# Performance work log

Measured on AMD Instinct MI355X. Metric: run time of the kernel, lower is better.

## Reference

```python
"""Hybrid parallel-head-group layer for a chunk-causal streaming encoder.

Each layer: RMSNorm -> one combined input projection whose output columns are
partitioned between a forgetting-attention (FoX) head group and an mLSTM head group.
Each group also has its own SiLU gate path. After the mixers run, a per-head RMSNorm
is applied to each group, each group is multiplied by its gate, the groups are
concatenated, and one output projection feeds a residual add. A final RMSNorm follows
the trunk.

Inputs:  x (BATCH, SEQ, D_MODEL) float32, per-layer parameters stacked on a leading DEPTH axis.
Output:  (BATCH, SEQ, D_MODEL)
"""
import jax
import jax.numpy as jnp
from jax import lax
import numpy as np

D_MODEL = 2048
BATCH = 4
SEQ = 4096
DEPTH = 1

CHUNK = 64
Q_BLOCK = 128
NORM_EPS = 1e-6
NEG_INF = -1e30

FOX_HEADS = 8
FOX_HEAD_DIM = D_MODEL // (2 * FOX_HEADS)
FOX_WIDTH = FOX_HEADS * FOX_HEAD_DIM

MLSTM_HEADS = 8
MLSTM_V_DIM = D_MODEL // (2 * MLSTM_HEADS)
MLSTM_QK_DIM = MLSTM_V_DIM // 2
MLSTM_V_WIDTH = MLSTM_HEADS * MLSTM_V_DIM
MLSTM_QK_WIDTH = MLSTM_HEADS * MLSTM_QK_DIM
CONV_WIDTH = 4

MIX_WIDTH = FOX_WIDTH + MLSTM_V_WIDTH

IN_SIZES = (FOX_WIDTH, FOX_WIDTH, FOX_WIDTH, FOX_WIDTH, FOX_HEADS,
            MLSTM_QK_WIDTH, MLSTM_QK_WIDTH, MLSTM_V_WIDTH, MLSTM_V_WIDTH, MLSTM_V_WIDTH,
            MLSTM_HEADS, MLSTM_HEADS)
IN_COLS = sum(IN_SIZES)


def rms_norm(x, g):
    xf = x.astype(jnp.float32)
    y = xf * lax.rsqrt(jnp.mean(xf * xf, axis=-1, keepdims=True) + NORM_EPS)
    return (y * g.astype(jnp.float32)).astype(x.dtype)


def head_rms_norm(y, g):
    h, d = y.shape[1], y.shape[3]
    yf = y.astype(jnp.float32)
    yf = yf * lax.rsqrt(jnp.mean(yf * yf, axis=-1, keepdims=True) + NORM_EPS)
    return (yf * g.reshape(h, d)[None, :, None, :].astype(jnp.float32)).astype(y.dtype)


def to_heads(t, n_heads):
    b, s, w = t.shape
    return t.reshape(b, s, n_heads, w // n_heads).transpose(0, 2, 1, 3)


def from_heads(t):
    b, h, s, d = t.shape
    return t.transpose(0, 2, 1, 3).reshape(b, s, h * d)


def causal_dwconv(u, w, bias):
    s = u.shape[1]
    up = jnp.pad(u, ((0, 0), (CONV_WIDTH - 1, 0), (0, 0)))
    y = up[:, 0:s] * w[0]
    for j in range(1, CONV_WIDTH):
        y = y + up[:, j:j + s] * w[j]
    return y + bias


def fox_attention(q, k, v, f_pre):
    '''Forgetting attention. q, k, v: (B, H, S, d); f_pre: (B, H, S) float32 forget logits.
    logit[t, s] = q_t.k_s / sqrt(d) + sum_{s<j<=t} log sigmoid(f_pre[j]), for s <= t.'''
    b, h, s, d = q.shape
    cum_logf = jnp.cumsum(jax.nn.log_sigmoid(f_pre), axis=-1)
    scale = d ** -0.5
    kpos = jnp.arange(s)

    def block(i):
        start = i * Q_BLOCK
        qb = lax.dynamic_slice_in_dim(q, start, Q_BLOCK, axis=2)
        fq = lax.dynamic_slice_in_dim(cum_logf, start, Q_BLOCK, axis=2)
        logits = jnp.einsum('bhqd,bhkd->bhqk', qb, k).astype(jnp.float32) * scale
        logits = logits + fq[..., :, None] - cum_logf[..., None, :]
        qpos = start + jnp.arange(Q_BLOCK)
        mask = kpos[None, :] <= qpos[:, None]
        p = jax.nn.softmax(jnp.where(mask, logits, NEG_INF), axis=-1)
        return jnp.einsum('bhqk,bhkd->bhqd', p.astype(v.dtype), v)

    out = lax.map(block, jnp.arange(s // Q_BLOCK))
    return out.transpose(1, 2, 0, 3, 4).reshape(b, h, s, d)


def mlstm_chunkwise(q, k, v, i_pre, log_f):
    '''Stabilised mLSTM in chunkwise-parallel form (all float32).
    q, k: (B, H, S, dk) with k pre-scaled by dk^-0.5; v: (B, H, S, dv);
    i_pre: (B, H, S) exponential input gate logits; log_f: (B, H, S) log sigmoid forget gate.
    State per head: C (dv, dk), n (dk), running-max stabiliser m.'''
    b, h, s, dk = q.shape
    dv = v.shape[-1]
    nc = s // CHUNK

    def chunks(t):
        return jnp.moveaxis(t.reshape(b, h, nc, CHUNK, *t.shape[3:]), 2, 0)

    causal = jnp.tril(jnp.ones((CHUNK, CHUNK), dtype=bool))

    def body(carry, inp):
        c_prev, n_prev, m_prev = carry
        qc, kc, vc, ic, fc = inp
        bcum = jnp.cumsum(fc, axis=-1)
        dmat = bcum[..., :, None] - bcum[..., None, :] + ic[..., None, :]
        dmat = jnp.where(causal, dmat, NEG_INF)
        inter = bcum + m_prev[..., None]
        m_t = jnp.maximum(inter, jnp.max(dmat, axis=-1))
        w_intra = jnp.exp(dmat - m_t[..., None])
        w_inter = jnp.exp(inter - m_t)
        sc = jnp.einsum('bhtd,bhsd->bhts', qc, kc) * w_intra
        num = (jnp.einsum('bhts,bhsv->bhtv', sc, vc)
               + w_inter[..., None] * jnp.einsum('bhtd,bhvd->bhtv', qc, c_prev))
        den = jnp.sum(sc, axis=-1) + w_inter * jnp.einsum('bhtd,bhd->bht', qc, n_prev)
        h_t = num / jnp.maximum(jnp.abs(den), jnp.exp(-m_t))[..., None]
        b_last = bcum[..., -1]
        w_s = b_last[..., None] - bcum + ic
        m_new = jnp.maximum(b_last + m_prev, jnp.max(w_s, axis=-1))
        decay = jnp.exp(b_last + m_prev - m_new)
        w_s = jnp.exp(w_s - m_new[..., None])
        c_new = decay[..., None, None] * c_prev + jnp.einsum('bhs,bhsv,bhsd->bhvd', w_s, vc, kc)
        n_new = decay[..., None] * n_prev + jnp.einsum('bhs,bhsd->bhd', w_s, kc)
        return (c_new, n_new, m_new), h_t

    init = (jnp.zeros((b, h, dv, dk), jnp.float32),
            jnp.zeros((b, h, dk), jnp.float32),
            jnp.zeros((b, h), jnp.float32))
    _, hs = lax.scan(body, init, (chunks(q), chunks(k), chunks(v), chunks(i_pre), chunks(log_f)))
    return jnp.moveaxis(hs, 0, 2).reshape(b, h, s, dv)


def setup_inputs(seed: int = 0) -> dict:
    key = jax.random.key(seed)
    ks = jax.random.split(key, 13)
    f32 = jnp.float32
    nrm = jax.random.normal
    x = nrm(ks[0], (BATCH, SEQ, D_MODEL), f32)
    norm_w = 1.0 + 0.02 * nrm(ks[1], (DEPTH, D_MODEL), f32)
    w_in = nrm(ks[2], (DEPTH, D_MODEL, IN_COLS), f32) * D_MODEL ** -0.5
    fox_f_bias = jnp.linspace(2.0, 5.0, FOX_HEADS, dtype=f32)[None, :] + 0.1 * nrm(ks[3], (DEPTH, FOX_HEADS), f32)
    conv_w = nrm(ks[4], (DEPTH, CONV_WIDTH, 2 * MLSTM_QK_WIDTH), f32) * CONV_WIDTH ** -0.5
    conv_b = 0.01 * nrm(ks[5], (DEPTH, 2 * MLSTM_QK_WIDTH), f32)
    mlstm_i_bias = -3.0 + 0.1 * nrm(ks[6], (DEPTH, MLSTM_HEADS), f32)
    mlstm_f_bias = jnp.linspace(3.0, 6.0, MLSTM_HEADS, dtype=f32)[None, :] + 0.1 * nrm(ks[7], (DEPTH, MLSTM_HEADS), f32)
    fox_out_norm_w = 1.0 + 0.02 * nrm(ks[8], (DEPTH, FOX_WIDTH), f32)
    mlstm_out_norm_w = 1.0 + 0.02 * nrm(ks[9], (DEPTH, MLSTM_V_WIDTH), f32)
    w_out = nrm(ks[10], (DEPTH, MIX_WIDTH, D_MODEL), f32) * MIX_WIDTH ** -0.5
    final_norm_w = 1.0 + 0.02 * nrm(ks[11], (D_MODEL,), f32)
    return {'x': x, 'norm_w': norm_w, 'w_in': w_in, 'fox_f_bias': fox_f_bias,
            'conv_w': conv_w, 'conv_b': conv_b, 'mlstm_i_bias': mlstm_i_bias,
            'mlstm_f_bias': mlstm_f_bias, 'fox_out_norm_w': fox_out_norm_w,
            'mlstm_out_norm_w': mlstm_out_norm_w, 'w_out': w_out, 'final_norm_w': final_norm_w}


def reference(x, norm_w, w_in, fox_f_bias, conv_w, conv_b, mlstm_i_bias, mlstm_f_bias,
              fox_out_norm_w, mlstm_out_norm_w, w_out, final_norm_w):
    f32 = jnp.float32
    split_idx = [int(v) for v in np.cumsum(IN_SIZES)[:-1]]
    for l in range(DEPTH):
        h = rms_norm(x, norm_w[l])
        proj = jnp.einsum('bsd,de->bse', h, w_in[l])
        (fq, fk, fv, fz, ff, mq, mk, mv, mo, mz, mi, mf) = jnp.split(proj, split_idx, axis=-1)

        f_pre = (ff + fox_f_bias[l]).astype(f32).transpose(0, 2, 1)
        ya = fox_attention(to_heads(fq, FOX_HEADS), to_heads(fk, FOX_HEADS),
                           to_heads(fv, FOX_HEADS), f_pre)
        ya = from_heads(head_rms_norm(ya, fox_out_norm_w[l])) * jax.nn.silu(fz)

        qk = jax.nn.silu(causal_dwconv(jnp.concatenate([mq, mk], axis=-1), conv_w[l], conv_b[l]))
        q_m = to_heads(qk[..., :MLSTM_QK_WIDTH], MLSTM_HEADS).astype(f32)
        k_m = to_heads(qk[..., MLSTM_QK_WIDTH:], MLSTM_HEADS).astype(f32) * MLSTM_QK_DIM ** -0.5
        v_m = to_heads(mv, MLSTM_HEADS).astype(f32)
        i_pre = (mi + mlstm_i_bias[l]).astype(f32).transpose(0, 2, 1)
        log_f = jax.nn.log_sigmoid((mf + mlstm_f_bias[l]).astype(f32)).transpose(0, 2, 1)
        hb = mlstm_chunkwise(q_m, k_m, v_m, i_pre, log_f)
        hb = (hb * jax.nn.sigmoid(to_heads(mo, MLSTM_HEADS).astype(f32))).astype(x.dtype)
        yb = from_heads(head_rms_norm(hb, mlstm_out_norm_w[l])) * jax.nn.silu(mz)

        y = jnp.concatenate([ya, yb], axis=-1)
        x = x + jnp.einsum('bse,ed->bsd', y, w_out[l])
    return rms_norm(x, final_norm_w)
```

## Files before the change

### kernel.hip

```cpp
#include <hip/hip_runtime.h>
#include <hip/hip_cooperative_groups.h>
#include <cstdio>
#include <cstdint>
namespace cg = cooperative_groups;

constexpr int BATCH = 4, SEQ = 4096, DM = 2048, M_TOK = BATCH * SEQ;
constexpr int NH = 8, HD = 128, DK = 64, CHUNK = 64, NCHUNK = SEQ / CHUNK;
constexpr int IN_COLS = 8216, NMAIN = 8192, NGATE = 32;
constexpr float NORM_EPS = 1e-6f;
constexpr float LOG2E = 1.4426950408889634f;
constexpr float QSCALE = 0.08838834764831845f * 1.4426950408889634f;

constexpr size_t MiB = 1u << 20;
constexpr size_t WS_CTL = 0;
constexpr size_t WS_KNRM = 1 * MiB, WS_KSUF = 1 * MiB + 8192, WS_KBND = 1 * MiB + 16384;
constexpr size_t WS_GATE = 2 * MiB;
constexpr size_t WS_ROWSS = 4 * MiB;
constexpr size_t WS_WGT = 6 * MiB;
constexpr size_t WS_KBIAS = 7 * MiB;
constexpr size_t WS_MST = 9 * MiB;
constexpr size_t WS_NLOC = 10 * MiB;
constexpr size_t WS_NPREV = 11 * MiB;
constexpr size_t WS_GV = 12 * MiB;
constexpr size_t WS_WOUT = 16 * MiB;
// ... 72 lines not shown
    __host__ __device__ bool next(int i, Unit& u) const {
        const long L = (long)i * G + c; if (L >= nwg) return false;
        int wgid = (int)L; { const int q = nwg / NXCD, r = nwg % NXCD, xcd = wgid % NXCD, off = wgid / NXCD; wgid = (xcd < r ? xcd * (q + 1) : r * (q + 1) + (xcd - r) * q) + off; }
        const int nig = WGM * nN, gid = wgid / nig, fm = gid * WGM, gsz = (nM - fm) < WGM ? (nM - fm) : WGM;
        u.pm = fm + ((wgid % nig) % gsz); u.pn = (wgid % nig) / gsz; return true;
    }
    __device__ __forceinline__ void a_ready(const Unit&) const {}
    __device__ __forceinline__ void done(const Unit&) const {}
};

__device__ __forceinline__ unsigned cvt_pk_bf16(float lo, float hi) { return pk2(lo, hi); }

struct XcdColOrder {
    int nM, nN, G, c;
    __host__ __device__ void init(int M, int N, int G_, int c_) { nM = M / BM; nN = N / BM; G = G_; c = c_; }
    __host__ __device__ bool next(int i, Unit& u) const {
        const int x = c & 7, j = c >> 3, per = nN >> 3, rows = (G >> 3) / per;
        u.pn = x * per + j / rows; u.pm = i * rows + j % rows; return u.pm < nM;
    }
    __device__ __forceinline__ void a_ready(const Unit&) const {}
    __device__ __forceinline__ void done(const Unit&) const {}
};

#ifndef STORE_AUX
#define STORE_AUX 16
#endif
struct EpiProj {
    static constexpr bool PERM = true, AFTER_DRAIN = false;
    unsigned char* secbase; float qscale;
    __device__ __forceinline__ void operator()(const f32x4 (&acc)[2][2][4][2], const Unit& u, int wr, int wc, int fr, int fq) const {
        const int sec = u.pn >> 2, t4 = u.pn & 3;
        const int row0 = u.pm * BM + wr * 64 + fr;
        bf16_t* base = (bf16_t*)(secbase + (size_t)sec * (32u << 20));
        const __amdgpu_buffer_rsrc_t rs = __builtin_amdgcn_make_buffer_rsrc((void*)secbase, 0, (int)(256u << 20), 0x00020000);
        const float sc = sec == 0 ? qscale : 1.f;
        size_t rstride, bjstride, off0;
        if (sec < 3) {
            const int b = row0 >> 12, s0 = row0 & 4095;
            rstride = 128; bjstride = (size_t)4096 * 128; off0 = ((size_t)(b * 8 + t4 * 2) * 4096 + s0) * 128 + wc * 32 + 8 * fq;
        } else {
            rstride = 1024; bjstride = 128; off0 = (size_t)row0 * 1024 + t4 * 256 + wc * 32 + 8 * fq;
        }
#pragma unroll
        for (int ai = 0; ai < 2; ++ai)
#pragma unroll
            for (int m = 0; m < 4; ++m) { bf16_t* rowp = base + off0 + (size_t)(ai * HALF + m * 16) * rstride;
#pragma unroll
                for (int bj = 0; bj < 2; ++bj) { f32x4 v0 = acc[ai][bj][m][0] * sc, v1 = acc[ai][bj][m][1] * sc;
                    u32x4 w; w.x = cvt_pk_bf16(v0[0], v0[1]); w.y = cvt_pk_bf16(v0[2], v0[3]); w.z = cvt_pk_bf16(v1[0], v1[1]); w.w = cvt_pk_bf16(v1[2], v1[3]);
                    __builtin_amdgcn_raw_buffer_store_b128(w, rs, (int)((const unsigned char*)(rowp + bj * bjstride) - secbase), 0, STORE_AUX); } }
    }
};
struct EpiOut {
    static constexpr bool PERM = true, AFTER_DRAIN = false;
    bf16_t* delta;
    __device__ __forceinline__ void operator()(const f32x4 (&acc)[2][2][4][2], const Unit& u, int wr, int wc, int fr, int fq) const {
        const int row0 = u.pm * BM + wr * 64 + fr; bf16_t* base = delta + (size_t)row0 * 2048 + u.pn * BM + wc * 32 + 8 * fq;
#pragma unroll
        for (int ai = 0; ai < 2; ++ai)
#pragma unroll
            for (int m = 0; m < 4; ++m) { bf16_t* rowp = base + (size_t)(ai * HALF + m * 16) * 2048;
#pragma unroll
                for (int bj = 0; bj < 2; ++bj) { const f32x4 v0 = acc[ai][bj][m][0], v1 = acc[ai][bj][m][1];
                    u32x4 w; w.x = cvt_pk_bf16(v0[0], v0[1]); w.y = cvt_pk_bf16(v0[2], v0[3]); w.z = cvt_pk_bf16(v1[0], v1[1]); w.w = cvt_pk_bf16(v1[2], v1[3]);
                    *(u32x4*)(rowp + bj * HALF) = w; } }
    }
};

template <class Epi, class Sched, bool ALIGN_EPI = false, bool SP2 = false>
__device__ __forceinline__ void gemm_phase(PG8_LAS unsigned char* lds, const Gemm g, const Sched& S, const Epi& E) {
    const int tid = threadIdx.x, wid = __builtin_amdgcn_readfirstlane(tid >> 6), lane = tid & 63, wr = wid >> 2, wc = wid & 3, fr = lane & 15, fq = lane >> 4;
    const int K = g.K, nt = K / BK;
    unsigned voffA[2], voffB[2];
// ... 276 lines not shown
#pragma unroll
      for (int j = 0; j < 4; ++j) { g[2 * j] = wr[128 * j]; g[2 * j + 1] = wr[128 * j + 1]; } }
    ORow RA, RB;
    int m = gw; orow_load(RA, x, delta, m < M_TOK ? m : M_TOK - 1, lane);
    for (; m < M_TOK; m += 2 * NGW) {
        const int mb = m + NGW, mc = m + 2 * NGW;
        orow_load(RB, x, delta, mb < M_TOK ? mb : M_TOK - 1, lane); __builtin_amdgcn_sched_barrier(0);
        orow_store(RA, g, a.out, m, lane); __builtin_amdgcn_sched_barrier(0);
        orow_load(RA, x, delta, mc < M_TOK ? mc : M_TOK - 1, lane); __builtin_amdgcn_sched_barrier(0);
        if (mb < M_TOK) orow_store(RB, g, a.out, mb, lane);
        __builtin_amdgcn_sched_barrier(0);
    }
}

namespace fox {
typedef short bf16x8 __attribute__((ext_vector_type(8)));
typedef short s16x4 __attribute__((ext_vector_type(4)));
typedef float f32x16 __attribute__((ext_vector_type(16)));
typedef unsigned u32x4 __attribute__((ext_vector_type(4)));
typedef LAS char* lptr;
constexpr int D = 128, NW = 8, QBLK = 32, KVBLK = 64, QB = NW * QBLK;
constexpr int SHM_V = KVBLK * D * 2, SHM_K = KVBLK * D * 2;
constexpr int OFF_V = 0, OFF_K = 2 * SHM_V, OFF_WS = 2 * SHM_V + 2 * SHM_K, OFF_KB = OFF_WS + NW * 64 * 4, OFF_VOTE = OFF_KB + 2 * 1024, LDS_NEED = OFF_VOTE + 64;
constexpr float THR2 = 11.5f;
#define KSWZ(row, colB) ((row) * 256 + ((colB) ^ (((row) & 7) << 4)))
#define SBAR() __builtin_amdgcn_sched_barrier(0)
__device__ __forceinline__ int v_st(int k, int c) { const int kk = (k & ~0xC) | ((k & 4) << 1) | ((k & 8) >> 1); return ((kk >> 3) * 4 + (c >> 5)) * 512 + ((kk & 7) * 32 + (c & 31)) * 2; }
__device__ __forceinline__ int v_rd_base(int lane) { return ((lane & 3) << 3) | (((lane >> 2) & 3) << 6) | (((lane >> 4) & 1) << 5) | (((lane >> 5) & 1) << 8); }
constexpr int v_rd_off(int d0, int ks, int half) { return d0 * 512 + ks * 4096 + half * 2048; }
__device__ __forceinline__ int crow(int r, int hi) { return (r & 3) + 8 * (r >> 2) + 4 * hi; }
__device__ __forceinline__ unsigned cvtpk(float lo, float hi) { return pk2(lo, hi); }
__device__ __forceinline__ void mask_tile(f32x16& p0, f32x16& p1, int dq) {
    const float NEG = -__builtin_inff();
#pragma unroll
    for (int r = 0; r < 16; ++r) { const int c = (r & 3) + 8 * (r >> 2);
        if (dq - c < 0) p0[r] = NEG;
        if (dq - c - 32 < 0) p1[r] = NEG; }
}
__device__ __forceinline__ void partialSM(f32x16& p0, f32x16& p1, float& m_reg, float& mn, float& alpha) {
    float pmax = p0[0];
#pragma unroll
    for (int r = 1; r < 16; ++r) pmax = fmaxf(pmax, p0[r]);
#pragma unroll
    for (int r = 0; r < 16; ++r) pmax = fmaxf(pmax, p1[r]);
    { auto rr = __builtin_amdgcn_permlane32_swap(__float_as_uint(pmax), __float_as_uint(pmax), false, false);
      pmax = fmaxf(__uint_as_float(rr[0]), __uint_as_float(rr[1])); }
// ... 38 lines not shown
        p0 = __builtin_amdgcn_mfma_f32_32x32x16_bf16(b0, qr[d0], p0, 0, 0, 0);
        p1 = __builtin_amdgcn_mfma_f32_32x32x16_bf16(b1, qr[d0], p1, 0, 0, 0); }
    { lptr a = lds + OFF_KB + KB * 1024 + r32 * 16;
        bf16x8 b0 = *(const LAS bf16x8*)(a);
        bf16x8 b1 = *(const LAS bf16x8*)(a + 512);
        p0 = __builtin_amdgcn_mfma_f32_32x32x16_bf16(b0, qone, p0, 0, 0, 0);
        p1 = __builtin_amdgcn_mfma_f32_32x32x16_bf16(b1, qone, p1, 0, 0, 0); }
    __builtin_amdgcn_s_setprio(0);
}
template <int VB>
__device__ __forceinline__ void pv_tile(f32x16* o, int vb0, bf16x8 pa0, bf16x8 pa1, bf16x8 pa2, bf16x8 pa3) {
#define TRRD(dst, off) asm volatile("ds_read_b64_tr_b16 %0, %1 offset:%2" : "=&v"(dst) : "v"(vb0), "i"(off) : "memory")
#define PV_D0(d0) do { s16x4 l0, l1, l2, l3, h0, h1, h2, h3; constexpr int b_ = OFF_V + VB * SHM_V + v_rd_off(d0, 0, 0); \
        TRRD(l0, b_); TRRD(h0, b_ + 2048); TRRD(l1, b_ + 4096); TRRD(h1, b_ + 6144); TRRD(l2, b_ + 8192); TRRD(h2, b_ + 10240); TRRD(l3, b_ + 12288); TRRD(h3, b_ + 14336); \
        asm volatile("s_waitcnt lgkmcnt(0)" ::: "memory"); SBAR();   \
        o[d0] = __builtin_amdgcn_mfma_f32_32x32x16_bf16(pa0, (bf16x8){l0[0], l0[1], l0[2], l0[3], h0[0], h0[1], h0[2], h0[3]}, o[d0], 0, 0, 0);   \
        o[d0] = __builtin_amdgcn_mfma_f32_32x32x16_bf16(pa1, (bf16x8){l1[0], l1[1], l1[2], l1[3], h1[0], h1[1], h1[2], h1[3]}, o[d0], 0, 0, 0);   \
        o[d0] = __builtin_amdgcn_mfma_f32_32x32x16_bf16(pa2, (bf16x8){l2[0], l2[1], l2[2], l2[3], h2[0], h2[1], h2[2], h2[3]}, o[d0], 0, 0, 0);   \
        o[d0] = __builtin_amdgcn_mfma_f32_32x32x16_bf16(pa3, (bf16x8){l3[0], l3[1], l3[2], l3[3], h3[0], h3[1], h3[2], h3[3]}, o[d0], 0, 0, 0); } while (0)
    __builtin_amdgcn_s_setprio(1); PV_D0(0); PV_D0(1); PV_D0(2); PV_D0(3); __builtin_amdgcn_s_setprio(0);
#undef PV_D0
#undef TRRD
}
struct BlockRef { const bf16* Q; const bf16* K; const bf16* V; const bf16* KB; const float* ksuf; const float* kbnd; int P0; int tok0; int h; };
struct Seam { bf16x8 qr[8]; bf16x8 st_v0, st_v1, st_k0, st_k1; u32x4 st_kb; };
#define VMW() asm volatile("s_waitcnt vmcnt(0)" ::: "memory")
#define BL128(rs, vo, so) __builtin_bit_cast(bf16x8, __builtin_amdgcn_raw_buffer_load_b128(rs, (int)(vo), (int)(so), 0))
#define SLOAD_H(k0) do { const int so_ = (k0) * 256; S.st_v0 = BL128(rsV, voffKV, so_); S.st_v1 = BL128(rsV, voffKV, so_ + 8192);              \
                         S.st_k0 = BL128(rsK, voffKV, so_); S.st_k1 = BL128(rsK, voffKV, so_ + 8192); \
                         S.st_kb = __builtin_amdgcn_raw_buffer_load_b128(rsB, lane * 16, (k0) * 16, 0); } while (0)
#define SWRITE_HK(bf) do { *(LAS bf16x8*)(lds + OFF_K + (bf) * SHM_K + kws) = S.st_k0; *(LAS bf16x8*)(lds + OFF_K + (bf) * SHM_K + kws + 32 * 256) = S.st_k1; \
                         if (wid == 0) *(LAS u32x4*)(lds + OFF_KB + (bf) * 1024 + lane * 16) = S.st_kb; } while (0)
#define SWRITE_HV(bf) do { *(LAS bf16x8*)(lds + OFF_V + (bf) * SHM_V + vst0) = S.st_v0; *(LAS bf16x8*)(lds + OFF_V + (bf) * SHM_V + vst1) = S.st_v1; } while (0)
#define SWRITE_H(bf) do { SWRITE_HV(bf); SWRITE_HK(bf); } while (0)
__device__ __forceinline__ __amdgpu_buffer_rsrc_t mk_rsrc(const void* p, unsigned bytes) {
    const unsigned long long v = (unsigned long long)p; const unsigned lo = __builtin_amdgcn_readfirstlane((unsigned)v), hi = __builtin_amdgcn_readfirstlane((unsigned)(v >> 32));
    return __builtin_amdgcn_make_buffer_rsrc((void*)(((unsigned long long)hi << 32) | lo), 0, bytes, 0x00020000);
}
struct EpiParams { const float* g; const bf16* FZ; bf16* Y; };
__device__ __forceinline__ void block(const BlockRef& cur, lptr lds, const EpiParams& E, unsigned* ctr, int blk, LAS int* slot) {
    Seam S;
    const int tid = threadIdx.x, wid = __builtin_amdgcn_readfirstlane(tid >> 6), lane = tid & 63, r32 = lane & 31, hi = lane >> 5;
    const int NT = (cur.P0 + QB) / KVBLK;
    int NTe = NT;
    LAS int* vote = (LAS int*)(lds + OFF_VOTE);
    const int qlo = cur.P0 + wid * QBLK, qm = qlo + r32 - 4 * hi;
    LAS float* ws = (LAS float*)(lds + OFF_WS) + wid * 64; LAS float* li_l = ws; LAS float* al_l = ws + 32;
// ... 82 lines not shown
            float y[16];
#pragma unroll
            for (int e = 0; e < 16; ++e) y[e] = x[e] * rs * g4[e >> 2][e & 3] * (zf[e] * __builtin_amdgcn_rcpf(1.f + __builtin_amdgcn_exp2f(-zf[e] * LOG2E)));
            u32x4 o0, o1; o0.x = cvtpk(y[0], y[1]); o0.y = cvtpk(y[2], y[3]); o0.z = cvtpk(y[4], y[5]); o0.w = cvtpk(y[6], y[7]);
            o1.x = cvtpk(y[8], y[9]); o1.y = cvtpk(y[10], y[11]); o1.z = cvtpk(y[12], y[13]); o1.w = cvtpk(y[14], y[15]);
            bf16* yp = E.Y + (tokr * 2048u + (unsigned)(cur.h * 128 + seg * 16));
            *(u32x4*)yp = o0; *(u32x4*)(yp + 8) = o1;
        }
    }
    __syncthreads();
#undef RESC
#undef KBASE
#undef MASKT
#undef HALF_STEP
}
#undef VMW
#undef BL128
#undef SLOAD_H
#undef SWRITE_HK
#undef SWRITE_HV
#undef SWRITE_H
#undef KSWZ
#undef SBAR
__device__ __forceinline__ BlockRef make_ref(const Args& a, int bh, int qb) {
    BlockRef r; const size_t hb = (size_t)bh * SEQ * 128;
    r.Q = (const bf16*)(a.ws + WS_SEC + SEC_FQ * SEC_BYTES) + hb + (size_t)qb * QB * 128;
    r.K = (const bf16*)(a.ws + WS_SEC + SEC_FK * SEC_BYTES) + hb; r.V = (const bf16*)(a.ws + WS_SEC + SEC_FV * SEC_BYTES) + hb;
    r.KB = (const bf16*)(a.ws + WS_KBIAS) + (size_t)bh * SEQ * 8;
    r.ksuf = (const float*)(a.ws + WS_KSUF) + bh * 64; r.kbnd = (const float*)(a.ws + WS_KBND) + bh * 64;
    r.P0 = qb * QB; r.tok0 = (bh >> 3) * SEQ + qb * QB; r.h = bh & 7; return r;
}
__device__ __forceinline__ void phase(const Args& a, lptr lds, int nblk, int blk) {
    const EpiParams E{a.in[IN_FOXNW], (const bf16*)(a.ws + WS_SEC + SEC_FZ * SEC_BYTES), (bf16*)(a.ws + WS_Y)};
    unsigned* ctr = (unsigned*)(a.ws + WS_CTL) + 1024; LAS int* slot = (LAS int*)(lds + OFF_VOTE + 32);
    if (threadIdx.x == 0) { int item = -1;
        for (int k = 0; k < 8; ++k) { const int q = (blk + k) & 7; const unsigned i = atomicAdd(&ctr[q * 64], 1u); if (i < 64u) { item = q * 64 + (int)i; break; } }
        *slot = item; }
    __syncthreads();
    for (;;) {
        const int item = __builtin_amdgcn_readfirstlane(*slot);
        if (item < 0) break;
        const int q = item >> 6, i = item & 63, qb = 15 - ((i & 31) >> 1), sl = 2 * (i >> 5) + (i & 1);
        const int h = (((q & 1) ? 0x7421 : 0x6530) >> (4 * sl)) & 0xF, bh = (q >> 1) * 8 + h;
        const BlockRef cur = make_ref(a, bh, qb);
        block(cur, lds, E, ctr, blk, slot);
    }
    __syncthreads();
}
__device__ __forceinline__ void knorm_pass(const Args& a, int nblk, int blk) {
    const int tid = threadIdx.x, lane = tid & 63, wave = tid >> 6; const int gw = blk * NW + wave, NGW = nblk * NW;
    const bf16* FK = (const bf16*)(a.ws + WS_SEC + SEC_FK * SEC_BYTES); float* KN = (float*)(a.ws + WS_KNRM);
    for (int it = gw; it < BATCH * NH * 64; it += NGW) {
        const u32x4* kr = (const u32x4*)(FK + (size_t)it * 64 * 128) + lane;
        u32x4 w[16];
#pragma unroll
        for (int c = 0; c < 16; ++c) w[c] = kr[64 * c];
        float mx = 0.f;
#pragma unroll
        for (int c = 0; c < 16; ++c) { const u32x4 v = w[c];
            float ss = (bflo(v.x) * bflo(v.x) + bfhi(v.x) * bfhi(v.x)) + (bflo(v.y) * bflo(v.y) + bfhi(v.y) * bfhi(v.y)) + (bflo(v.z) * bflo(v.z) + bfhi(v.z) * bfhi(v.z)) + (bflo(v.w) * bflo(v.w) + bfhi(v.w) * bfhi(v.w));
            ss += __shfl_xor(ss, 1); ss += __shfl_xor(ss, 2); ss += __shfl_xor(ss, 4); ss += __shfl_xor(ss, 8);
            mx = fmaxf(mx, ss); }
        mx = fmaxf(mx, __shfl_xor(mx, 16)); mx = fmaxf(mx, __shfl_xor(mx, 32));
        if (lane == 0) KN[it] = sqrtf(mx) * 1.001f;
    }
}
__device__ __forceinline__ void ksuf_pass(const Args& a, int nblk, int blk) {
    const int tid = threadIdx.x, lane = tid & 63;
    if (tid < 64) for (int bh = blk; bh < BATCH * NH; bh += nblk) {
        float v = ((const float*)(a.ws + WS_KNRM))[bh * 64 + lane];
#pragma unroll
        for (int o = 1; o < 64; o <<= 1) { const float t = __shfl_up(v, o); if (lane >= o) v = fmaxf(v, t); }
        ((float*)(a.ws + WS_KSUF))[bh * 64 + lane] = v; }
}
}

namespace ml {
typedef short bf16x8 __attribute__((ext_vector_type(8)));
typedef short s16x4 __attribute__((ext_vector_type(4)));
typedef float f32x16 __attribute__((ext_vector_type(16)));
typedef unsigned u32x4 __attribute__((ext_vector_type(4)));
typedef LAS char* lptr;
constexpr int ROWP = 144;
__device__ __forceinline__ int crow(int r, int hi) { return (r & 3) + 8 * (r >> 2) + 4 * hi; }
__device__ __forceinline__ int t_st(int k, int c) { const int kk = (k & ~0xC) | ((k & 4) << 1) | ((k & 8) >> 1); return ((kk >> 3) * 4 + (c >> 5)) * 512 + ((kk & 7) * 32 + (c & 31)) * 2; }
__device__ __forceinline__ int t_rd_base(int lane) { return ((lane & 3) << 3) | (((lane >> 2) & 3) << 6) | (((lane >> 4) & 1) << 5) | (((lane >> 5) & 1) << 8); }
#define TRFRAG(dst, addr, ks) do { s16x4 l_, h_; asm volatile("ds_read_b64_tr_b16 %0, %1 offset:%2" : "=&v"(l_) : "v"(addr), "i"((ks) * 4096) : "memory"); \
        asm volatile("ds_read_b64_tr_b16 %0, %1 offset:%2" : "=&v"(h_) : "v"(addr), "i"((ks) * 4096 + 2048) : "memory"); \
        asm volatile("s_waitcnt lgkmcnt(0)" ::: "memory"); __builtin_amdgcn_sched_barrier(0); \
        dst = (bf16x8){l_[0], l_[1], l_[2], l_[3], h_[0], h_[1], h_[2], h_[3]}; } while (0)
__device__ __forceinline__ void unpack8(const u32x4 r, float* f) { f[0] = bflo(r.x); f[1] = bfhi(r.x); f[2] = bflo(r.y); f[3] = bfhi(r.y); f[4] = bflo(r.z); f[5] = bfhi(r.z); f[6] = bflo(r.w); f[7] = bfhi(r.w); }

__device__ __forceinline__ float fexp(float x) { return __builtin_amdgcn_exp2f(x * LOG2E); }
__device__ __forceinline__ float fsigmoid(float x) { return __builtin_amdgcn_rcpf(1.f + fexp(-x)); }
__device__ __forceinline__ float rdlane63(float v) { return __builtin_bit_cast(float, __builtin_amdgcn_readlane(__builtin_bit_cast(int, v), 63)); }
struct M1Pre { u32x4 raw[5]; u32x4 vr[2]; pg8::f32x4 cw[8]; pg8::f32x4 cb[2]; float lf, ig; };
// ... 70 lines not shown
            const int vb = wid & 3, db = wid >> 2;
            const int va = (int)(uintptr_t)lds + t_rd_base(lane) + vb * 512, ka = (int)(uintptr_t)lds + KOFF + t_rd_base(lane) + db * 512;
            f32x16 acc = {};
            bf16x8 A, Bf;
            TRFRAG(A, va, 0); TRFRAG(Bf, ka, 0); acc = __builtin_amdgcn_mfma_f32_32x32x16_bf16(A, Bf, acc, 0, 0, 0);
            TRFRAG(A, va, 1); TRFRAG(Bf, ka, 1); acc = __builtin_amdgcn_mfma_f32_32x32x16_bf16(A, Bf, acc, 0, 0, 0);
            TRFRAG(A, va, 2); TRFRAG(Bf, ka, 2); acc = __builtin_amdgcn_mfma_f32_32x32x16_bf16(A, Bf, acc, 0, 0, 0);
            TRFRAG(A, va, 3); TRFRAG(Bf, ka, 3); acc = __builtin_amdgcn_mfma_f32_32x32x16_bf16(A, Bf, acc, 0, 0, 0);
            bf16* KL = (bf16*)(a.ws + WS_KLOC) + (size_t)g * 8192;
#pragma unroll
            for (int r = 0; r < 16; ++r) { const float nb = __shfl_xor(acc[r], 1); if ((r32 & 1) == 0) *(unsigned*)(KL + (vb * 32 + crow(r, hi)) * 64 + db * 32 + r32) = pk2(acc[r], nb); }
        }
        if (tid < 64) { float n = 0.f;
#pragma unroll
            for (int w = 0; w < 8; ++w) n += npart[w * 64 + tid];
            ((float*)(a.ws + WS_NLOC))[(size_t)g * 64 + tid] = n; }
        if (!more) break;
        g = gnext; par ^= 1;
    }
    __syncthreads();
}

__device__ __forceinline__ float rdlane(float v, int l) { return __builtin_bit_cast(float, __builtin_amdgcn_readlane(__builtin_bit_cast(int, v), l)); }
__device__ __forceinline__ void m2_scan(const Args& a, int nblk, int blk) {
    const int tid = threadIdx.x, lane = tid & 63;
    for (int vb = blk; vb < 256; vb += nblk) {
        const int bh = vb >> 3, e0 = ((vb & 7) * 512 + tid) * 2;
        const unsigned* KL = (const unsigned*)((const bf16*)(a.ws + WS_KLOC) + (size_t)bh * 64 * 8192 + e0); unsigned* CP = (unsigned*)((bf16*)(a.ws + WS_CPREV) + (size_t)bh * 64 * 8192 + e0);
        const float* NL = (const float*)(a.ws + WS_NLOC) + (size_t)bh * 64 * 64 + 2 * tid; float* NP = (float*)(a.ws + WS_NPREV) + (size_t)bh * 64 * 64 + 2 * tid;
        float* MST = (float*)(a.ws + WS_MST) + (size_t)bh * 64 * 4;
        const bool do_n = ((vb & 7) == 0) && tid < 32, do_m = ((vb & 7) == 0) && tid == 0;
        const float2 ab = *(const float2*)(MST + lane * 4);
        float c0 = 0.f, c1 = 0.f, n0 = 0.f, n1 = 0.f, m = 0.f;
#pragma unroll
        for (int cb = 0; cb < 64; cb += 32) {
            unsigned kl[32]; float2 nl[32];
#pragma unroll
            for (int j = 0; j < 32; ++j) kl[j] = KL[(size_t)(cb + j) * 4096];
            if (do_n) {
#pragma unroll
                for (int j = 0; j < 32; ++j) nl[j] = *(const float2*)(NL + (cb + j) * 64); }
#pragma unroll
            for (int j = 0; j < 32; ++j) {
                const float am = rdlane(ab.x, cb + j), bl = rdlane(ab.y, cb + j);
                CP[(size_t)(cb + j) * 4096] = pk2(c0, c1);
                if (do_n) *(float2*)(NP + (cb + j) * 64) = make_float2(n0, n1);
                if (do_m) MST[(cb + j) * 4 + 2] = m;
                const float mn = fmaxf(bl + m, am), fC = __builtin_amdgcn_exp2f((bl + m - mn) * LOG2E), fK = __builtin_amdgcn_exp2f((am - mn) * LOG2E);
                c0 = fC * c0 + fK * bflo(kl[j]); c1 = fC * c1 + fK * bfhi(kl[j]);
                if (do_n) { n0 = fC * n0 + fK * nl[j].x; n1 = fC * n1 + fK * nl[j].y; }
                m = mn;
            }
        }
    }
}

struct M3Pre { u32x4 qv, kv, vr[2], cp[2]; float gmrow, mprev, bc, gm, u, np; };
__device__ __forceinline__ void m3_load_front(const Args& a, int g, M3Pre& P) {
    const int tid = threadIdx.x; const int bh = g >> 6, c = g & 63, b = bh >> 3, h = bh & 7; const int s0 = c * 64, tok0 = b * SEQ + s0;
    const int prow = tid >> 3, pc = (tid & 7) * 8;
    P.qv = *(const u32x4*)((const bf16*)(a.ws + WS_QC) + ((size_t)bh * SEQ + s0 + prow) * 64 + pc);
    P.kv = *(const u32x4*)((const bf16*)(a.ws + WS_KC) + ((size_t)bh * SEQ + s0 + prow) * 64 + pc);
    const bf16* MV = (const bf16*)(a.ws + WS_SEC + SEC_MV * SEC_BYTES); const bf16* CP = (const bf16*)(a.ws + WS_CPREV) + (size_t)g * 8192;
#pragma unroll
    for (int i = 0; i < 2; ++i) { const int ci = tid + 512 * i, s = ci >> 4, vc = (ci & 15) * 8; P.vr[i] = *(const u32x4*)(MV + (size_t)(tok0 + s) * 1024 + h * 128 + vc);
        P.cp[i] = *(const u32x4*)(CP + (size_t)ci * 8); }
    const float* GV = (const float*)(a.ws + WS_GV) + (size_t)g * 192;
    P.gmrow = GV[64 + prow]; P.mprev = ((const float*)(a.ws + WS_MST))[(size_t)g * 4 + 2];
    if (tid < 64) { P.bc = GV[tid]; P.gm = GV[64 + tid]; P.u = GV[128 + tid]; P.np = ((const float*)(a.ws + WS_NPREV))[(size_t)g * 64 + tid]; }
}
__device__ __forceinline__ void m3_phase(const Args& a, lptr lds, int nblk, int blk) {
    const int tid = threadIdx.x, lane = tid & 63, wid = __builtin_amdgcn_readfirstlane(tid >> 6), r32 = lane & 31, hi = lane >> 5;
    constexpr int QIMG = 16384, KIMG = 25600, SIMG = 34816, QPIMG = 44032, CPIMG = 53248, FARR = 71680, GNOFF = 74240, HIMG = 78336, HP = 132;
    LAS float* fu = (LAS float*)(lds + FARR); LAS float* fMt = fu + 64; LAS float* fwi = fu + 128; LAS float* fmt = fu + 192; LAS float* fnp = fu + 256; LAS float* fqn = fu + 320; LAS float* fdsp = fu + 384;
    LAS float* gn = (LAS float*)(lds + GNOFF); LAS float* himg = (LAS float*)(lds + HIMG); LAS float* fhd = (LAS float*)(lds + 112128 + 64);
    constexpr int NITEM = BATCH * NH * NCHUNK;
    unsigned* ctr = (unsigned*)(a.ws + WS_CTL) + 2048; LAS int* qslot = (LAS int*)(lds + 112128);
    if (tid == 0) { qslot[0] = (int)atomicAdd(ctr, 1u); qslot[1] = (int)atomicAdd(ctr, 1u); }
    for (int i = tid; i < 1024; i += NTHREADS) gn[i] = a.in[IN_MNW][i];
    __syncthreads();
    int g = __builtin_amdgcn_readfirstlane(qslot[0]), gnext = __builtin_amdgcn_readfirstlane(qslot[1]);
    __syncthreads();
    if (g >= NITEM) return;
    M3Pre P; m3_load_front(a, g, P);
    const int prow = tid >> 3, pc = (tid & 7) * 8, seg = tid & 7; int qpar = 0;
    for (;;) {
        const int bh = g >> 6, c = g & 63, b = bh >> 3, h = bh & 7; const int tok0 = b * SEQ + c * 64;
        if (tid == 0) qslot[qpar] = (int)atomicAdd(ctr, 1u);
        { const float Mtr = fmaxf(P.mprev, P.gmrow), wi = fexp(P.mprev - Mtr);
#pragma unroll
          for (int i = 0; i < 2; ++i) { const int ci = tid + 512 * i, s = ci >> 4, vc = (ci & 15) * 8; *(LAS u32x4*)(lds + t_st(s, vc)) = P.vr[i];
              const int v = ci >> 3, dc = (ci & 7) * 8; *(LAS u32x4*)(lds + CPIMG + v * ROWP + dc * 2) = P.cp[i]; }
          *(LAS u32x4*)(lds + QIMG + prow * ROWP + pc * 2) = P.qv; *(LAS u32x4*)(lds + KIMG + prow * ROWP + pc * 2) = P.kv;
          float f[8]; unpack8(P.qv, f); u32x4 o; o.x = pk2(f[0] * wi, f[1] * wi); o.y = pk2(f[2] * wi, f[3] * wi); o.z = pk2(f[4] * wi, f[5] * wi); o.w = pk2(f[6] * wi, f[7] * wi);
          *(LAS u32x4*)(lds + QPIMG + prow * ROWP + pc * 2) = o;
          if (tid < 64) { const float Mt = fmaxf(P.mprev, P.gm); fu[tid] = P.u; fMt[tid] = Mt; fwi[tid] = fexp(P.mprev - Mt); fmt[tid] = P.bc + Mt; fnp[tid] = P.np; } }
        const bf16* MO = (const bf16*)(a.ws + WS_SEC + SEC_MO * SEC_BYTES) + (size_t)(tok0 + prow) * 1024 + h * 128 + seg * 16;
        const bf16* MZ = (const bf16*)(a.ws + WS_SEC + SEC_MZ * SEC_BYTES) + (size_t)(tok0 + prow) * 1024 + h * 128 + seg * 16;
        const u32x4 mo0 = *(const u32x4*)MO, mo1 = *(const u32x4*)(MO + 8), mz0 = *(const u32x4*)MZ, mz1 = *(const u32x4*)(MZ + 8);
        const bool more = gnext < NITEM;
        M3Pre Pn; m3_load_front(a, more ? gnext : g, Pn);
// ... 153 lines not shown
#endif
#ifndef PROBE_FLAGS
#define PROBE_FLAGS 0
#endif
#define REP(k)
#define IN(k) (lo <= (k) && (k) < hi)
#define SEAM(k) do { if (IN(k) && IN((k) + 1)) xcd_barrier(bar); } while (0)
    if (IN(0)) { REP(0) phase_prep(a, lds, nblk, blk); }
    SEAM(0);
    if (IN(1)) REP(1) {
        for (int c = blk; c < M_TOK / 64; c += nblk) gate_unit(a, lds, c);
        pg8::Gemm g{(const pg8::bf16_t*)(a.ws + WS_XN), (const pg8::bf16_t*)(a.ws + WS_WIN), M_TOK, NMAIN, DM};
        pg8::EpiProj E{a.ws + WS_SEC, QSCALE};
        if (nblk == 256) { pg8::XcdColOrder S; S.init(M_TOK, NMAIN, nblk, blk); pg8::gemm_phase<pg8::EpiProj, pg8::XcdColOrder, true, true>(lds, g, S, E); }
        else { pg8::StaticOrder S; S.init(M_TOK, NMAIN, nblk, blk); pg8::gemm_phase<pg8::EpiProj, pg8::StaticOrder, true, true>(lds, g, S, E); }
    }
    SEAM(1);
    if (IN(2)) {
        for (int it = blk; it < BATCH * NH * 8; it += nblk) fox_cumsum_item(a, lds, it);
        fox::knorm_pass(a, nblk, blk);
        ml::m1_phase(a, (ml::lptr)lds, nblk, blk);
    }
    SEAM(2);
    if (IN(3) && !(a.flags & 16)) { fox::ksuf_pass(a, nblk, blk); ml::m2_scan(a, nblk, blk); }
    SEAM(3);
    if (IN(4)) {
        REP(4) fox::phase(a, (fox::lptr)lds, nblk, blk);
        REP(41) ml::m3_phase(a, (ml::lptr)lds, nblk, blk);
    }
    SEAM(4);
    if (IN(5)) REP(5) {
        pg8::Gemm g{(const pg8::bf16_t*)(a.ws + WS_Y), (const pg8::bf16_t*)(a.ws + WS_WOUT), M_TOK, DM, DM};
        pg8::StaticOrder S; S.init(M_TOK, DM, nblk, blk);
        pg8::EpiOut E{(pg8::bf16_t*)(a.ws + WS_DELTA)};
        pg8::gemm_phase<pg8::EpiOut, pg8::StaticOrder, true, true>(lds, g, S, E);
    }
    SEAM(5);
    if (IN(6)) { REP(6) phase_final(a, nblk, blk); }
#undef IN
#undef SEAM
}

#ifndef MK_N_LAUNCHES
#define MK_N_LAUNCHES 1
#endif
extern "C" void kernel_launch(void* const* d_in, const int* in_sizes, int n_in, void* d_out, int out_size, void* d_ws, size_t ws_size, hipStream_t stream) {
    static int grid = 0;
    if (grid == 0) {
        if (n_in != 12 || in_sizes[0] != M_TOK * DM || in_sizes[2] != DM * IN_COLS || out_size != M_TOK * DM || ws_size < WS_END) {
// ... 24 lines not shown
```

Baseline: 946.2 us.

## Remove scan phase barrier by overlapping mLSTM state scan with FoX phase

Result: no change. 934.6 us (-1.2%).

```diff
diff --git a/kernel.hip b/kernel.hip
--- a/kernel.hip
+++ b/kernel.hip
@@ -118,9 +118,6 @@
     __device__ __forceinline__ void done(const Unit&) const {}
 };
 
-#ifndef STORE_AUX
-#define STORE_AUX 16
-#endif
 struct EpiProj {
     static constexpr bool PERM = true, AFTER_DRAIN = false;
     unsigned char* secbase; float qscale;
@@ -128,7 +125,6 @@
         const int sec = u.pn >> 2, t4 = u.pn & 3;
         const int row0 = u.pm * BM + wr * 64 + fr;
         bf16_t* base = (bf16_t*)(secbase + (size_t)sec * (32u << 20));
-        const __amdgpu_buffer_rsrc_t rs = __builtin_amdgcn_make_buffer_rsrc((void*)secbase, 0, (int)(256u << 20), 0x00020000);
         const float sc = sec == 0 ? qscale : 1.f;
         size_t rstride, bjstride, off0;
         if (sec < 3) {
@@ -144,7 +140,7 @@
 #pragma unroll
                 for (int bj = 0; bj < 2; ++bj) { f32x4 v0 = acc[ai][bj][m][0] * sc, v1 = acc[ai][bj][m][1] * sc;
                     u32x4 w; w.x = cvt_pk_bf16(v0[0], v0[1]); w.y = cvt_pk_bf16(v0[2], v0[3]); w.z = cvt_pk_bf16(v1[0], v1[1]); w.w = cvt_pk_bf16(v1[2], v1[3]);
-                    __builtin_amdgcn_raw_buffer_store_b128(w, rs, (int)((const unsigned char*)(rowp + bj * bjstride) - secbase), 0, STORE_AUX); } }
+                    __builtin_nontemporal_store(w, (u32x4*)(rowp + bj * bjstride)); } }
     }
 };
 struct EpiOut {
@@ -467,6 +463,7 @@
 constexpr int D = 128, NW = 8, QBLK = 32, KVBLK = 64, QB = NW * QBLK;
 constexpr int SHM_V = KVBLK * D * 2, SHM_K = KVBLK * D * 2;
 constexpr int OFF_V = 0, OFF_K = 2 * SHM_V, OFF_WS = 2 * SHM_V + 2 * SHM_K, OFF_KB = OFF_WS + NW * 64 * 4, OFF_VOTE = OFF_KB + 2 * 1024, LDS_NEED = OFF_VOTE + 64;
+constexpr int OFF_KSUF = 73728;
 constexpr float THR2 = 11.5f;
 #define KSWZ(row, colB) ((row) * 256 + ((colB) ^ (((row) & 7) << 4)))
 #define SBAR() __builtin_amdgcn_sched_barrier(0)
@@ -551,7 +548,7 @@
 #undef PV_D0
 #undef TRRD
 }
-struct BlockRef { const bf16* Q; const bf16* K; const bf16* V; const bf16* KB; const float* ksuf; const float* kbnd; int P0; int tok0; int h; };
+struct BlockRef { const bf16* Q; const bf16* K; const bf16* V; const bf16* KB; const LAS float* ksuf; const float* kbnd; int P0; int tok0; int h; };
 struct Seam { bf16x8 qr[8]; bf16x8 st_v0, st_v1, st_k0, st_k1; u32x4 st_kb; };
 #define VMW() asm volatile("s_waitcnt vmcnt(0)" ::: "memory")
 #define BL128(rs, vo, so) __builtin_bit_cast(bf16x8, __builtin_amdgcn_raw_buffer_load_b128(rs, (int)(vo), (int)(so), 0))
@@ -680,17 +677,24 @@
 #undef SWRITE_H
 #undef KSWZ
 #undef SBAR
-__device__ __forceinline__ BlockRef make_ref(const Args& a, int bh, int qb) {
+__device__ __forceinline__ BlockRef make_ref(const Args& a, lptr lds, int bh, int qb) {
     BlockRef r; const size_t hb = (size_t)bh * SEQ * 128;
     r.Q = (const bf16*)(a.ws + WS_SEC + SEC_FQ * SEC_BYTES) + hb + (size_t)qb * QB * 128;
     r.K = (const bf16*)(a.ws + WS_SEC + SEC_FK * SEC_BYTES) + hb; r.V = (const bf16*)(a.ws + WS_SEC + SEC_FV * SEC_BYTES) + hb;
     r.KB = (const bf16*)(a.ws + WS_KBIAS) + (size_t)bh * SEQ * 8;
-    r.ksuf = (const float*)(a.ws + WS_KSUF) + bh * 64; r.kbnd = (const float*)(a.ws + WS_KBND) + bh * 64;
+    r.ksuf = (const LAS float*)(lds + OFF_KSUF) + bh * 64; r.kbnd = (const float*)(a.ws + WS_KBND) + bh * 64;
     r.P0 = qb * QB; r.tok0 = (bh >> 3) * SEQ + qb * QB; r.h = bh & 7; return r;
 }
 __device__ __forceinline__ void phase(const Args& a, lptr lds, int nblk, int blk) {
     const EpiParams E{a.in[IN_FOXNW], (const bf16*)(a.ws + WS_SEC + SEC_FZ * SEC_BYTES), (bf16*)(a.ws + WS_Y)};
     unsigned* ctr = (unsigned*)(a.ws + WS_CTL) + 1024; LAS int* slot = (LAS int*)(lds + OFF_VOTE + 32);
+    {
+        const int lane = threadIdx.x & 63, w4 = (threadIdx.x >> 6) * 4; float v[4];
+#pragma unroll
+        for (int k = 0; k < 4; ++k) v[k] = ((const float*)(a.ws + WS_KNRM))[(w4 + k) * 64 + lane];
+#pragma unroll
+        for (int k = 0; k < 4; ++k) ((LAS float*)(lds + OFF_KSUF))[(w4 + k) * 64 + lane] = wave_scan_max(v[k]);
+    }
     if (threadIdx.x == 0) { int item = -1;
         for (int k = 0; k < 8; ++k) { const int q = (blk + k) & 7; const unsigned i = atomicAdd(&ctr[q * 64], 1u); if (i < 64u) { item = q * 64 + (int)i; break; } }
         *slot = item; }
@@ -698,9 +702,9 @@
     for (;;) {
         const int item = __builtin_amdgcn_readfirstlane(*slot);
         if (item < 0) break;
-        const int q = item >> 6, i = item & 63, qb = 15 - ((i & 31) >> 1), sl = 2 * (i >> 5) + (i & 1);
+        const int q = item >> 6, i = item & 63, qb = 15 - (i >> 2), sl = i & 3;
         const int h = (((q & 1) ? 0x7421 : 0x6530) >> (4 * sl)) & 0xF, bh = (q >> 1) * 8 + h;
-        const BlockRef cur = make_ref(a, bh, qb);
+        const BlockRef cur = make_ref(a, lds, bh, qb);
         block(cur, lds, E, ctr, blk, slot);
     }
     __syncthreads();
@@ -722,14 +726,6 @@
         mx = fmaxf(mx, __shfl_xor(mx, 16)); mx = fmaxf(mx, __shfl_xor(mx, 32));
         if (lane == 0) KN[it] = sqrtf(mx) * 1.001f;
     }
-}
-__device__ __forceinline__ void ksuf_pass(const Args& a, int nblk, int blk) {
-    const int tid = threadIdx.x, lane = tid & 63;
-    if (tid < 64) for (int bh = blk; bh < BATCH * NH; bh += nblk) {
-        float v = ((const float*)(a.ws + WS_KNRM))[bh * 64 + lane];
-#pragma unroll
-        for (int o = 1; o < 64; o <<= 1) { const float t = __shfl_up(v, o); if (lane >= o) v = fmaxf(v, t); }
-        ((float*)(a.ws + WS_KSUF))[bh * 64 + lane] = v; }
 }
 }
 
@@ -846,37 +842,65 @@
 }
 
 __device__ __forceinline__ float rdlane(float v, int l) { return __builtin_bit_cast(float, __builtin_amdgcn_readlane(__builtin_bit_cast(int, v), l)); }
-__device__ __forceinline__ void m2_scan(const Args& a, int nblk, int blk) {
+template <bool NST> __device__ __forceinline__ void m2_item_t(const Args& a, int vb) {
     const int tid = threadIdx.x, lane = tid & 63;
-    for (int vb = blk; vb < 256; vb += nblk) {
-        const int bh = vb >> 3, e0 = ((vb & 7) * 512 + tid) * 2;
-        const unsigned* KL = (const unsigned*)((const bf16*)(a.ws + WS_KLOC) + (size_t)bh * 64 * 8192 + e0); unsigned* CP = (unsigned*)((bf16*)(a.ws + WS_CPREV) + (size_t)bh * 64 * 8192 + e0);
-        const float* NL = (const float*)(a.ws + WS_NLOC) + (size_t)bh * 64 * 64 + 2 * tid; float* NP = (float*)(a.ws + WS_NPREV) + (size_t)bh * 64 * 64 + 2 * tid;
-        float* MST = (float*)(a.ws + WS_MST) + (size_t)bh * 64 * 4;
-        const bool do_n = ((vb & 7) == 0) && tid < 32, do_m = ((vb & 7) == 0) && tid == 0;
-        const float2 ab = *(const float2*)(MST + lane * 4);
-        float c0 = 0.f, c1 = 0.f, n0 = 0.f, n1 = 0.f, m = 0.f;
-#pragma unroll
-        for (int cb = 0; cb < 64; cb += 32) {
-            unsigned kl[32]; float2 nl[32];
-#pragma unroll
-            for (int j = 0; j < 32; ++j) kl[j] = KL[(size_t)(cb + j) * 4096];
-            if (do_n) {
-#pragma unroll
-                for (int j = 0; j < 32; ++j) nl[j] = *(const float2*)(NL + (cb + j) * 64); }
-#pragma unroll
-            for (int j = 0; j < 32; ++j) {
-                const float am = rdlane(ab.x, cb + j), bl = rdlane(ab.y, cb + j);
-                CP[(size_t)(cb + j) * 4096] = pk2(c0, c1);
-                if (do_n) *(float2*)(NP + (cb + j) * 64) = make_float2(n0, n1);
-                if (do_m) MST[(cb + j) * 4 + 2] = m;
-                const float mn = fmaxf(bl + m, am), fC = __builtin_amdgcn_exp2f((bl + m - mn) * LOG2E), fK = __builtin_amdgcn_exp2f((am - mn) * LOG2E);
-                c0 = fC * c0 + fK * bflo(kl[j]); c1 = fC * c1 + fK * bfhi(kl[j]);
-                if (do_n) { n0 = fC * n0 + fK * nl[j].x; n1 = fC * n1 + fK * nl[j].y; }
-                m = mn;
-            }
-        }
-    }
+    const int bh = vb >> 3, e0 = ((vb & 7) * 512 + tid) * 2;
+    const unsigned* KL = (const unsigned*)((const bf16*)(a.ws + WS_KLOC) + (size_t)bh * 64 * 8192 + e0); unsigned* CP = (unsigned*)((bf16*)(a.ws + WS_CPREV) + (size_t)bh * 64 * 8192 + e0);
+    float* MST = (float*)(a.ws + WS_MST) + (size_t)bh * 64 * 4;
+    const float2 ab = *(const float2*)(MST + lane * 4);
+    unsigned kl[64]; float nl[NST ? 64 : 1];
+#pragma unroll
+    for (int j = 0; j < 64; ++j) kl[j] = KL[(size_t)j * 4096];
+    if (NST) { const float* NL = (const float*)(a.ws + WS_NLOC) + (size_t)bh * 64 * 64 + lane;
+#pragma unroll
+        for (int j = 0; j < 64; ++j) nl[j] = NL[j * 64]; }
+    float B = ab.y, A = ab.x;
+#pragma unroll
+    for (int o = 1; o < 64; o <<= 1) { const float Bp = __shfl_up(B, o), Ap = __shfl_up(A, o); if (lane >= o) { A = fmaxf(Ap + B, A); B = Bp + B; } }
+    const float mc = fmaxf(B, A);
+    float mp = __shfl_up(mc, 1); if (lane == 0) mp = 0.f;
+    const float fCv = __builtin_amdgcn_exp2f((ab.y + mp - mc) * LOG2E), fKv = __builtin_amdgcn_exp2f((ab.x - mc) * LOG2E);
+    if (NST) MST[lane * 4 + 2] = mp;
+    float* NP = (float*)(a.ws + WS_NPREV) + (size_t)bh * 64 * 64 + lane;
+    float c0 = 0.f, c1 = 0.f, n0 = 0.f;
+#pragma unroll
+    for (int j = 0; j < 64; ++j) {
+        const float fC = rdlane(fCv, j), fK = rdlane(fKv, j);
+        CP[(size_t)j * 4096] = pk2(c0, c1);
+        c0 = fC * c0 + fK * bflo(kl[j]); c1 = fC * c1 + fK * bfhi(kl[j]);
+        if (NST) { NP[j * 64] = n0; n0 = fC * n0 + fK * nl[j]; }
+    }
+}
+__device__ __forceinline__ void m2_item(const Args& a, int vb) {
+    if ((vb & 7) == 0 && __builtin_amdgcn_readfirstlane(threadIdx.x >> 6) == 0) m2_item_t<true>(a, vb); else m2_item_t<false>(a, vb);
+}
+#ifndef M2_MASK
+#define M2_MASK 3
+#endif
+constexpr int M2_CTR_DONE = 2176;
+__device__ __forceinline__ void m2_worker(const Args& a, int nblk, int blk) {
+    unsigned n = 0;
+    if (nblk == 256) {
+        if (((blk >> 3) & M2_MASK) != 0) return;
+        constexpr int NWK = 256 / (M2_MASK + 1);
+        const int w = ((blk >> 3) / (M2_MASK + 1)) * 8 + (blk & 7);
+        for (int vb = w; vb < 256; vb += NWK) { m2_item(a, vb); ++n; }
+    } else for (int vb = blk; vb < 256; vb += nblk) { m2_item(a, vb); ++n; }
+    asm volatile("s_waitcnt vmcnt(0)" ::: "memory");
+    __syncthreads();
+    if (threadIdx.x == 0 && n) {
+        __builtin_amdgcn_fence(__ATOMIC_RELEASE, "agent");
+        asm volatile("s_waitcnt vmcnt(0)" ::: "memory");
+        (void)__hip_atomic_fetch_add((unsigned*)(a.ws + WS_CTL) + M2_CTR_DONE, n, __ATOMIC_RELAXED, __HIP_MEMORY_SCOPE_AGENT);
+    }
+}
+__device__ __forceinline__ void m2_wait_all(const Args& a) {
+    unsigned* done = (unsigned*)(a.ws + WS_CTL) + M2_CTR_DONE; unsigned sp = 0;
+    while (__hip_atomic_load(done, __ATOMIC_RELAXED, __HIP_MEMORY_SCOPE_AGENT) < 256u) { __builtin_amdgcn_s_sleep(2); if (++sp > (1u << 22)) break; }
+#ifndef M2_NOACQ
+    __builtin_amdgcn_fence(__ATOMIC_ACQUIRE, "agent");
+    asm volatile("s_waitcnt vmcnt(0)" ::: "memory");
+#endif
 }
 
 struct M3Pre { u32x4 qv, kv, vr[2], cp[2]; float gmrow, mprev, bc, gm, u, np; };
@@ -900,7 +924,7 @@
     LAS float* gn = (LAS float*)(lds + GNOFF); LAS float* himg = (LAS float*)(lds + HIMG); LAS float* fhd = (LAS float*)(lds + 112128 + 64);
     constexpr int NITEM = BATCH * NH * NCHUNK;
     unsigned* ctr = (unsigned*)(a.ws + WS_CTL) + 2048; LAS int* qslot = (LAS int*)(lds + 112128);
-    if (tid == 0) { qslot[0] = (int)atomicAdd(ctr, 1u); qslot[1] = (int)atomicAdd(ctr, 1u); }
+    if (tid == 0) { qslot[0] = (int)atomicAdd(ctr, 1u); qslot[1] = (int)atomicAdd(ctr, 1u); m2_wait_all(a); }
     for (int i = tid; i < 1024; i += NTHREADS) gn[i] = a.in[IN_MNW][i];
     __syncthreads();
     int g = __builtin_amdgcn_readfirstlane(qslot[0]), gnext = __builtin_amdgcn_readfirstlane(qslot[1]);
@@ -1100,9 +1124,8 @@
         ml::m1_phase(a, (ml::lptr)lds, nblk, blk);
     }
     SEAM(2);
-    if (IN(3) && !(a.flags & 16)) { fox::ksuf_pass(a, nblk, blk); ml::m2_scan(a, nblk, blk); }
-    SEAM(3);
     if (IN(4)) {
+        ml::m2_worker(a, nblk, blk);
         REP(4) fox::phase(a, (fox::lptr)lds, nblk, blk);
         REP(41) ml::m3_phase(a, (ml::lptr)lds, nblk, blk);
     }
```
